# Performance work log

Measured on AMD Instinct MI355X. Metric: run time of the kernel, lower is better.

## Reference

```python
"""One layer of a hybrid autoregressive decoder trunk with parallel gated token mixers (Griffin-style merge).

Inputs:
  x    (BATCH, SEQ, D_MODEL)   residual stream
  mem  (BATCH, N_MEM, D_MODEL) fixed memory tokens, read by cross-attention
  per-layer parameters stacked along a leading DEPTH axis, plus a final RMSNorm gain.
Output:
  (BATCH, SEQ, D_MODEL) final-RMSNormed residual stream.

Layer:
  n = RMSNorm(h)
  [qA kA vA | qkvB aB bB zB | qC | gates] = n @ W_in      (one combined input projection)
  A: sliding-window (128) GQA with learned per-head sinks, NoPE, banded 128-blocks
  B: gated DeltaNet: causal depthwise conv(4)+SiLU on q/k/v, L2-normed q/k,
     per-head decay g = -exp(A_log)*softplus(a+dt_bias), beta = sigmoid(b),
     chunked (64) delta rule, gated RMSNorm with SiLU(z)
  C: 4-head cross-attention from qC into RMSNorm(mem) @ W_mem_kv (NoPE)
  merged = sum_i sigmoid(gate_i) * (y_i @ W_up_i);  h += merged @ W_out
  h += relu(RMSNorm(h) @ W1)^2 @ W2
  return RMSNorm(h)
"""
import math
import jax, jax.numpy as jnp
from jax import lax

D_MODEL = 2048
BATCH = 2
SEQ = 8192
DEPTH = 1

SWA_Q_HEADS = 16
SWA_KV_HEADS = 2
SWA_HEAD_DIM = 64
SWA_WINDOW = 128
GDN_HEADS = 4
GDN_HEAD_DIM = 128
GDN_CONV = 4
GDN_CHUNK = 64
N_MEM = 256
XA_HEADS = 4
XA_HEAD_DIM = 128
D_FF = 4 * D_MODEL
N_BRANCH = 3
RMS_EPS = 1e-6
L2_EPS = 1e-6

SWA_Q_W = SWA_Q_HEADS * SWA_HEAD_DIM
SWA_KV_W = SWA_KV_HEADS * SWA_HEAD_DIM
GDN_W = GDN_HEADS * GDN_HEAD_DIM
XA_W = XA_HEADS * XA_HEAD_DIM
IN_SPLITS = (SWA_Q_W, SWA_KV_W, SWA_KV_W, 3 * GDN_W, GDN_HEADS, GDN_HEADS, GDN_W, XA_W, N_BRANCH * D_MODEL)
IN_WIDTH = sum(IN_SPLITS)


def rms_norm(x, g):
    xf = x.astype(jnp.float32)
    y = xf * lax.rsqrt(jnp.mean(xf * xf, axis=-1, keepdims=True) + RMS_EPS)
    return (y * g.astype(jnp.float32)).astype(x.dtype)


def l2_norm(x):
    return x * lax.rsqrt(jnp.sum(x * x, axis=-1, keepdims=True) + L2_EPS)


def split_cols(t, sizes):
    idx, acc = [], 0
    for s in sizes[:-1]:
        acc += s
        idx.append(acc)
    return jnp.split(t, idx, axis=-1)


def sliding_window_attention(q, k, v, sinks):
    B, S, HQ, hd = q.shape
    HKV = k.shape[2]
    G = HQ // HKV
    W = SWA_WINDOW
    nb = S // W
    qb = q.reshape(B, nb, W, HKV, G, hd)
    kb = k.reshape(B, nb, W, HKV, hd)
    vb = v.reshape(B, nb, W, HKV, hd)

    def with_prev(t):
        prev = jnp.pad(t, ((0, 0), (1, 0), (0, 0), (0, 0), (0, 0)))[:, :-1]
        return jnp.concatenate([prev, t], axis=2)

    kc, vc = with_prev(kb), with_prev(vb)
    s = jnp.einsum('bnqhgd,bnkhd->bnhgqk', qb, kc).astype(jnp.float32) * (hd ** -0.5)
    qi = jnp.arange(W)[:, None]
    kj = jnp.arange(2 * W)[None, :]
    band = (kj > qi) & (kj <= qi + W)
    not_pad = (jnp.arange(nb)[:, None, None] > 0) | (kj >= W)[None]
    mask = band[None] & not_pad
    s = jnp.where(mask[None, :, None, None], s, -jnp.inf)
    sk = sinks.astype(jnp.float32).reshape(HKV, G)[None, None, :, :, None, None]
    m = jnp.maximum(jnp.max(s, axis=-1, keepdims=True), sk)
    p = jnp.exp(s - m)
    denom = jnp.sum(p, axis=-1, keepdims=True) + jnp.exp(sk - m)
    pr = (p / denom).astype(v.dtype)
    o = jnp.einsum('bnhgqk,bnkhd->bnqhgd', pr, vc)
    return o.reshape(B, S, HQ * hd)


def causal_depthwise_conv(x, w):
    K, C = w.shape
    return lax.conv_general_dilated(
        x, w.reshape(K, 1, C), window_strides=(1,), padding=[(K - 1, 0)],
        dimension_numbers=('NWC', 'WIO', 'NWC'), feature_group_count=C)


def chunked_gated_delta_rule(q, k, v, g, beta):
    B, S, H, dk = q.shape
    dv = v.shape[-1]
    C = GDN_CHUNK
    N = S // C

    def to_chunks(t):
        return t.reshape(B, N, C, H, -1).transpose(1, 0, 3, 2, 4)

    qc, kc, vc = to_chunks(q), to_chunks(k), to_chunks(v)
    gc = g.reshape(B, N, C, H).transpose(1, 0, 3, 2)
    bc = beta.reshape(B, N, C, H).transpose(1, 0, 3, 2)
    gcum = jnp.cumsum(gc, axis=-1)
    causal = jnp.tril(jnp.ones((C, C), dtype=bool))
    strict = jnp.tril(jnp.ones((C, C), dtype=bool), k=-1)
    decay = jnp.exp(jnp.where(causal, gcum[..., :, None] - gcum[..., None, :], -jnp.inf))
    kk = jnp.einsum('nbhcd,nbhed->nbhce', kc, kc)
    lower = jnp.where(strict, bc[..., :, None] * kk * decay, 0.0)
    a_mat = jnp.eye(C, dtype=q.dtype) + lower
    rhs = jnp.concatenate([vc * bc[..., None], kc * (bc * jnp.exp(gcum))[..., None]], axis=-1)
    sol = lax.linalg.triangular_solve(a_mat, rhs, left_side=True, lower=True, unit_diagonal=True)
    u, w = sol[..., :dv], sol[..., dv:]
    qk = jnp.einsum('nbhcd,nbhed->nbhce', qc, kc) * decay
    q_dec = qc * jnp.exp(gcum)[..., None]
    k_dec = kc * jnp.exp(gcum[..., -1:] - gcum)[..., None]
    g_last = jnp.exp(gcum[..., -1])

    def step(state, inp):
        qk_i, qd_i, kd_i, u_i, w_i, gl_i = inp
        v_new = u_i - jnp.einsum('bhcd,bhde->bhce', w_i, state)
        o = jnp.einsum('bhcd,bhde->bhce', qd_i, state) + jnp.einsum('bhce,bhef->bhcf', qk_i, v_new)
        state = state * gl_i[..., None, None] + jnp.einsum('bhcd,bhce->bhde', kd_i, v_new)
        return state, o

    state0 = jnp.zeros((B, H, dk, dv), dtype=q.dtype)
    _, o = lax.scan(step, state0, (qk, q_dec, k_dec, u, w, g_last))
    return o.transpose(1, 0, 3, 2, 4).reshape(B, S, H, dv)


def gated_deltanet(qkv, a, b, z, conv_w, a_log, dt_bias, norm_w):
    B, S, _ = qkv.shape
    H, dh = GDN_HEADS, GDN_HEAD_DIM
    f32 = jnp.float32
    qkv = jax.nn.silu(causal_depthwise_conv(qkv, conv_w))
    q, k, v = jnp.split(qkv, 3, axis=-1)
    q = l2_norm(q.reshape(B, S, H, dh).astype(f32)) * (dh ** -0.5)
    k = l2_norm(k.reshape(B, S, H, dh).astype(f32))
    v = v.reshape(B, S, H, dh).astype(f32)
    beta = jax.nn.sigmoid(b.astype(f32))
    g = -jnp.exp(a_log.astype(f32)) * jax.nn.softplus(a.astype(f32) + dt_bias.astype(f32))
    o = chunked_gated_delta_rule(q, k, v, g, beta)
    o = rms_norm(o, norm_w) * jax.nn.silu(z.reshape(B, S, H, dh).astype(f32))
    return o.reshape(B, S, H * dh).astype(qkv.dtype)


def memory_cross_attention(q, mkv):
    B, S, _ = q.shape
    q = q.reshape(B, S, XA_HEADS, XA_HEAD_DIM)
    mk, mv = jnp.split(mkv, 2, axis=-1)
    mk = mk.reshape(B, N_MEM, XA_HEADS, XA_HEAD_DIM)
    mv = mv.reshape(B, N_MEM, XA_HEADS, XA_HEAD_DIM)
    s = jnp.einsum('bshd,bmhd->bhsm', q, mk).astype(jnp.float32) * (XA_HEAD_DIM ** -0.5)
    p = jax.nn.softmax(s, axis=-1).astype(mv.dtype)
    return jnp.einsum('bhsm,bmhd->bshd', p, mv).reshape(B, S, XA_W)


def setup_inputs(seed: int = 0) -> dict:
    key = jax.random.key(seed)
    ks = jax.random.split(key, 20)
    f32 = jnp.float32
    L, D = DEPTH, D_MODEL

    def nrm(k, shape, scale):
        return jax.random.normal(k, shape, f32) * scale

    x = nrm(ks[0], (BATCH, SEQ, D), 1.0)
    mem = nrm(ks[1], (BATCH, N_MEM, D), 1.0)
    g_mix = 1.0 + nrm(ks[2], (L, D), 0.02)
    w_in = nrm(ks[3], (L, D, IN_WIDTH), D ** -0.5)
    sinks = nrm(ks[4], (L, SWA_Q_HEADS), 0.5)
    conv_w = nrm(ks[5], (L, GDN_CONV, 3 * GDN_W), GDN_CONV ** -0.5)
    a_log = jnp.log(jax.random.uniform(ks[6], (L, GDN_HEADS), f32, 1.0, 16.0))
    dt = jnp.exp(jax.random.uniform(ks[7], (L, GDN_HEADS), f32, math.log(1e-3), math.log(1e-1)))
    dt_bias = dt + jnp.log(-jnp.expm1(-dt))
    gdn_norm_w = 1.0 + nrm(ks[8], (L, GDN_HEAD_DIM), 0.02)
    g_mem = 1.0 + nrm(ks[9], (L, D), 0.02)
    w_mem_kv = nrm(ks[10], (L, D, 2 * XA_W), D ** -0.5)
    w_swa_up = nrm(ks[11], (L, SWA_Q_W, D), SWA_Q_W ** -0.5)
    w_gdn_up = nrm(ks[12], (L, GDN_W, D), GDN_W ** -0.5)
    w_xa_up = nrm(ks[13], (L, XA_W, D), XA_W ** -0.5)
    w_out = nrm(ks[14], (L, D, D), D ** -0.5)
    g_mlp = 1.0 + nrm(ks[15], (L, D), 0.02)
    w_mlp_in = nrm(ks[16], (L, D, D_FF), D ** -0.5)
    w_mlp_out = nrm(ks[17], (L, D_FF, D), D_FF ** -0.5)
    g_final = 1.0 + nrm(ks[18], (D,), 0.02)
    return {'x': x, 'mem': mem, 'g_mix': g_mix, 'w_in': w_in, 'sinks': sinks, 'conv_w': conv_w,
            'a_log': a_log, 'dt_bias': dt_bias, 'gdn_norm_w': gdn_norm_w, 'g_mem': g_mem,
            'w_mem_kv': w_mem_kv, 'w_swa_up': w_swa_up, 'w_gdn_up': w_gdn_up, 'w_xa_up': w_xa_up,
            'w_out': w_out, 'g_mlp': g_mlp, 'w_mlp_in': w_mlp_in, 'w_mlp_out': w_mlp_out,
            'g_final': g_final}


def reference(x, mem, g_mix, w_in, sinks, conv_w, a_log, dt_bias, gdn_norm_w, g_mem, w_mem_kv,
              w_swa_up, w_gdn_up, w_xa_up, w_out, g_mlp, w_mlp_in, w_mlp_out, g_final):
    B, S, D = x.shape
    h = x
    for l in range(DEPTH):
        n = rms_norm(h, g_mix[l])
        p = n @ w_in[l]
        q_a, k_a, v_a, qkv_b, a_b, b_b, z_b, q_c, gate_logits = split_cols(p, IN_SPLITS)
        y_a = sliding_window_attention(
            q_a.reshape(B, S, SWA_Q_HEADS, SWA_HEAD_DIM),
            k_a.reshape(B, S, SWA_KV_HEADS, SWA_HEAD_DIM),
            v_a.reshape(B, S, SWA_KV_HEADS, SWA_HEAD_DIM), sinks[l])
        y_b = gated_deltanet(qkv_b, a_b, b_b, z_b, conv_w[l], a_log[l], dt_bias[l], gdn_norm_w[l])
        mkv = rms_norm(mem, g_mem[l]) @ w_mem_kv[l]
        y_c = memory_cross_attention(q_c, mkv)
        g_a, g_b, g_c = jnp.split(jax.nn.sigmoid(gate_logits), N_BRANCH, axis=-1)
        merged = g_a * (y_a @ w_swa_up[l]) + g_b * (y_b @ w_gdn_up[l]) + g_c * (y_c @ w_xa_up[l])
        h = h + merged @ w_out[l]
        u = rms_norm(h, g_mlp[l]) @ w_mlp_in[l]
        h = h + jnp.square(jax.nn.relu(u)) @ w_mlp_out[l]
    return rms_norm(h, g_final)
```

## Files before the change

kernel.hip:

```cpp
#include <hip/hip_runtime.h>
#include <hip/hip_cooperative_groups.h>
#include <cstdio>
#include <cstdint>
#include <cmath>
namespace pg8 {
#define PG8_LAS __attribute__((address_space(3)))
typedef unsigned short bf16_t;
typedef short bf16x8 __attribute__((ext_vector_type(8)));
typedef float f32x4 __attribute__((ext_vector_type(4)));
typedef unsigned u32x4 __attribute__((ext_vector_type(4)));
constexpr int BM = 256, BK = 64, HALF = 128, HTB = HALF * BK * 2  , STAGE_BYTES = 8 * HTB, NXCD = 8, WGM = 8;

__host__ __device__ __forceinline__ int lds_byte(int r, int c) { const int st = (r >> 4) * 2 + (c >> 5), rr = r & 15, cc = c & 31, ob = rr * 64 + cc * 2; return st * 1024 + (ob ^ (((ob >> 9) & 1) << 5)); }
__host__ __device__ __forceinline__ void stage_rc(int b, int& R, int& C) { const int st = b / 1024, sb = b % 1024, swz = sb ^ (((sb >> 9) & 1) << 5); R = (st >> 1) * 16 + swz / 64; C = (st & 1) * 32 + (swz % 64) / 2; }
__host__ __device__ __forceinline__ int perm32(int rho) { const int n = rho >> 4, i = rho & 15; return 8 * (i >> 2) + 4 * n + (i & 3); }

struct Unit { int pm, pn; };
struct Gemm { const bf16_t* A; const bf16_t* Bt; int M, N, K; };

struct StaticOrder {
    int nM, nN, nwg, G, c;
    __host__ __device__ void init(int M, int N, int G_, int c_) { nM = M / BM; nN = N / BM; nwg = nM * nN; G = G_; c = c_; }
    __host__ __device__ bool next(int i, Unit& u) const {
        const long L = (long)i * G + c; if (L >= nwg) return false;
// ... 184 lines not shown
        if constexpr (!Epi::AFTER_DRAIN) { E(acc, cur, wr, wc, fr, fq); S.done(cur); }
        if (!has_next) break;
#pragma unroll
        for (int a = 0; a < 2; ++a)
#pragma unroll
            for (int b = 0; b < 2; ++b)
#pragma unroll
                for (int m = 0; m < 4; ++m)
#pragma unroll
                    for (int n = 0; n < 2; ++n) acc[a][b][m][n] = (f32x4){0.f, 0.f, 0.f, 0.f};
        cur = nxt; cA = nA; cB = nB; ++ui;
        if constexpr (ALIGN_EPI) { if (wr == 1) PG8_BAR; }
    }
    PG8_WAIT_V(0);
    if constexpr (!ALIGN_EPI) { if (wr == 0) PG8_BAR; }
    PG8_BAR;
    if constexpr (Epi::AFTER_DRAIN) { E.fused(acc, cur, wr, wc, fr, fq, lds, wid, lane); S.done(cur); }
#undef PG8_SA
#undef PG8_SB
#undef PG8_STAGE
#undef PG8_LDA
#undef PG8_LDB
#undef PG8_MMA
#undef PG8_WAIT_V
#undef PG8_WAIT_L
#undef PG8_BAR
#undef PG8_SCHED
}
}
#ifndef PG8_SP2
#define PG8_SP2 true
#endif
#define REP_P2 1
#define REP_SCAN 1
#define REP_P0 1
#ifndef PG8_ALIGN
#define PG8_ALIGN true
#endif
constexpr int BATCH = 2, SEQ = 8192, DM = 2048, MTOK = BATCH * SEQ, NMEM = 256, DFF = 8192;
constexpr int INW = 9992, N1 = 9984;
constexpr int C_QKVB = 0, C_ZB = 1536, C_QA = 2048, C_KA = 3072, C_VA = 3200, C_QC = 3328, C_GATE = 3840;
constexpr int O_AB = 2816;
constexpr float RMS_EPS = 1e-6f;
constexpr size_t MiB = 1u << 20;
constexpr size_t WS_CNT = 720896;
constexpr size_t WS_SSQ1 = 0, WS_SSQ2 = 65536, WS_AB = 131072, WS_GL = 655360, WS_MKV = 1 * MiB, WS_MEMN = 2 * MiB;
constexpr size_t WS_WINT = 4 * MiB, WS_WMKVT = 43 * MiB, WS_WSWAT = 47 * MiB, WS_WGDNT = 51 * MiB, WS_WXAT = 53 * MiB, WS_WOUTT = 55 * MiB;
constexpr size_t WS_P = 64 * MiB;
constexpr size_t WS_MERGED = 448 * MiB, WS_HB = 64 * MiB, WS_END = 512 * MiB;
constexpr size_t WS_GW = 376 * MiB, WS_GQD = 392 * MiB, WS_GKDT = 408 * MiB, WS_GQK = 424 * MiB, WS_GU = 432 * MiB;
constexpr size_t WS_W1T = 4 * MiB;
constexpr int NA = 2048;
constexpr size_t WS_HMID = 128 * MiB, WS_W2T = 384 * MiB;
constexpr int LDS_BYTES = 147456;

#define LAS __attribute__((address_space(3)))
typedef unsigned short bf16;
typedef short h8 __attribute__((ext_vector_type(8)));
typedef float v4f __attribute__((ext_vector_type(4)));
typedef float v16f __attribute__((ext_vector_type(16)));
typedef unsigned v4u __attribute__((ext_vector_type(4)));
typedef unsigned v2u __attribute__((ext_vector_type(2)));
#define MFMA32(a, b, c) __builtin_amdgcn_mfma_f32_32x32x16_bf16((a), (b), (c), 0, 0, 0)
__device__ __forceinline__ unsigned pk2(float lo, float hi) { return pg8::cvt_pk_bf16(lo, hi); }
__device__ __forceinline__ bf16 f2bf(float f) { return (bf16)(pk2(f, 0.f) & 0xffffu); }
__device__ __forceinline__ float bflo(unsigned w) { return __uint_as_float(w << 16); }
__device__ __forceinline__ float bfhi(unsigned w) { return __uint_as_float(w & 0xffff0000u); }
__device__ __forceinline__ int swap23(int p) { return (p & ~12) | ((p & 4) << 1) | ((p & 8) >> 1); }
__device__ __forceinline__ int crow(int r, int hi) { return (r & 3) + 8 * (r >> 2) + 4 * hi; }
__device__ __forceinline__ float wave_sum(float v) {
#pragma unroll
    for (int o = 1; o < 64; o <<= 1) v += __shfl_xor(v, o);
    return v;
}
#define LDS_BARRIER() asm volatile("s_waitcnt lgkmcnt(0)\n\ts_barrier" ::: "memory")
__device__ __forceinline__ float sigmoidf_(float x) { return __builtin_amdgcn_rcpf(1.0f + __expf(-x)); }

__device__ __forceinline__ void tr_load(float (&v)[32], const float* W, int ldw, int col0src, int kb, int nb, int lane) {
    const int k0 = 64 * kb, n0 = 32 * nb;
#pragma unroll
    for (int i = 0; i < 32; ++i) v[i] = W[(size_t)(k0 + 2 * i + (lane >> 5)) * ldw + col0src + n0 + (lane & 31)];
}
__device__ __forceinline__ void tr_store(const float (&v)[32], const float* kscale, int K, bf16* WT, LAS float* scr, int kb, int nb, int lane) {
    const int k0 = 64 * kb, n0 = 32 * nb;
#pragma unroll
    for (int i = 0; i < 32; ++i) { const int kk = 2 * i + (lane >> 5); float x = v[i]; if (kscale) x *= kscale[k0 + kk]; scr[kk * 33 + (lane & 31)] = x; }
    asm volatile("s_waitcnt lgkmcnt(0)" ::: "memory");
    const int c = lane & 7;
#pragma unroll
    for (int j = 0; j < 4; ++j) { const int n = (lane >> 3) + 8 * j; const LAS float* sp = scr + (8 * c) * 33 + n;
        v4u o; o.x = pk2(sp[0 * 33], sp[1 * 33]); o.y = pk2(sp[2 * 33], sp[3 * 33]); o.z = pk2(sp[4 * 33], sp[5 * 33]); o.w = pk2(sp[6 * 33], sp[7 * 33]);
        *(v4u*)(WT + (size_t)(n0 + n) * K + k0 + 8 * c) = o; }
    asm volatile("s_waitcnt lgkmcnt(0)" ::: "memory");
}
__device__ __forceinline__ int win_csrc(bool skip_ab, int nb) { if (!skip_ab) return 0; const int c0 = nb * 32; return (c0 < 1536) ? 1280 : (c0 < 2048) ? (2824 - 1536) : (c0 < 3328) ? -2048 : 8; }
__device__ __forceinline__ void transpose_matrix(const float* W, int ldw, int K, int N, bool skip_ab, const float* kscale, bf16* WT, LAS float* scr, int gw, int NGW, int& off, int lane) {
    const int nblk = N / 32, items = (K / 64) * nblk;
    int start = (gw - (off % NGW)); if (start < 0) start += NGW;
    off += items;
    if (start >= items) return;
    float va[32], vb[32];
    tr_load(va, W, ldw, win_csrc(skip_ab, start % nblk), start / nblk, start % nblk, lane);
    for (int it = start; it < items; it += 2 * NGW) {
        const int it1 = it + NGW, it2 = it + 2 * NGW;
        if (it1 < items) tr_load(vb, W, ldw, win_csrc(skip_ab, it1 % nblk), it1 / nblk, it1 % nblk, lane);
        tr_store(va, kscale, K, WT, scr, it / nblk, it % nblk, lane);
        if (it1 < items) {
// ... 99 lines not shown
#pragma unroll
        for (int rg = 0; rg < 4; ++rg) { v2u w; w.x = pk2(o[d][4 * rg] * inv, o[d][4 * rg + 1] * inv); w.y = pk2(o[d][4 * rg + 2] * inv, o[d][4 * rg + 3] * inv);
            *(v2u*)(Og + 32 * d + 8 * rg + 4 * hi) = w; }
}
__device__ __forceinline__ void put8T(LAS bf16* VTs, int d0, int row, v4u v) {
    VTs[(d0 + 0) * 264 + row] = (bf16)(v.x & 0xffffu); VTs[(d0 + 1) * 264 + row] = (bf16)(v.x >> 16);
    VTs[(d0 + 2) * 264 + row] = (bf16)(v.y & 0xffffu); VTs[(d0 + 3) * 264 + row] = (bf16)(v.y >> 16);
    VTs[(d0 + 4) * 264 + row] = (bf16)(v.z & 0xffffu); VTs[(d0 + 5) * 264 + row] = (bf16)(v.z >> 16);
    VTs[(d0 + 6) * 264 + row] = (bf16)(v.w & 0xffffu); VTs[(d0 + 7) * 264 + row] = (bf16)(v.w >> 16);
}
__device__ __forceinline__ void swa_unit(int unit, const bf16* P, bf16* YA, const float* sinks, LAS unsigned char* lds, int tid) {
    const int nb = unit & 63, kvh = (unit >> 6) & 1, b = unit >> 7, lane = tid & 63, wave = tid >> 6, lr = lane & 31, hi = lane >> 5;
    LAS bf16* Ks = (LAS bf16*)lds; LAS bf16* VTs = (LAS bf16*)(lds + 256 * 72 * 2);
    const long rowbase = (long)b * SEQ + nb * 128 - 128;
    const int head = kvh * 8 + wave; const float sink = sinks[head];
    h8 qA[4], qB[4];
#define SWA_LOADQ(dst, qt_) do { _Pragma("unroll") for (int s_ = 0; s_ < 4; ++s_) dst[s_] = *(const h8*)(P + ((size_t)b * SEQ + nb * 128 + (qt_) * 32 + lr) * N1 + C_QA + head * 64 + 16 * s_ + 8 * hi); } while (0)
    SWA_LOADQ(qA, 0);
#pragma unroll
    for (int i = 0; i < 4; ++i) { const int id = tid + 512 * i, row = id & 255, ch = id >> 8;
        v4u kv = (v4u){0u, 0u, 0u, 0u}, vv = (v4u){0u, 0u, 0u, 0u};
        if (nb > 0 || row >= 128) { const bf16* src = P + (size_t)(rowbase + row) * N1; kv = *(const v4u*)(src + C_KA + kvh * 64 + ch * 8); vv = *(const v4u*)(src + C_VA + kvh * 64 + ch * 8); }
        *(LAS v4u*)(Ks + row * 72 + ch * 8) = kv; put8T(VTs, ch * 8, row, vv); }
    LDS_BARRIER();
#pragma unroll 1
    for (int qp = 0; qp < 2; ++qp) { const int qt = 2 * qp; const size_t tok = (size_t)b * SEQ + nb * 128 + qt * 32;
        SWA_LOADQ(qB, qt + 1);
        attn_wave<64, true>(Ks, VTs, qA, YA + (tok + lr) * 1024 + head * 64, 1024, qt, qt + 5, qt * 32, nb > 0, 0.125f, sink, lane);
        if (qp == 0) SWA_LOADQ(qA, 2);
        attn_wave<64, true>(Ks, VTs, qB, YA + (tok + 32 + lr) * 1024 + head * 64, 1024, qt + 1, qt + 6, (qt + 1) * 32, nb > 0, 0.125f, sink, lane); }
    LDS_BARRIER();
#undef SWA_LOADQ
}
__device__ __forceinline__ void xa_unit(int unit, const bf16* P, const bf16* MKV, bf16* YC, LAS unsigned char* lds, int tid) {
    const int qblk = unit & 31, h = (unit >> 5) & 3, b = unit >> 7, lane = tid & 63, wave = tid >> 6, lr = lane & 31, hi = lane >> 5;
    LAS bf16* Ks = (LAS bf16*)lds; LAS bf16* VTs = (LAS bf16*)(lds + 256 * 136 * 2);
    const size_t tok = (size_t)b * SEQ + qblk * 256 + wave * 32;
    h8 qf[8];
#pragma unroll
    for (int s = 0; s < 8; ++s) qf[s] = *(const h8*)(P + (tok + lr) * N1 + C_QC + h * 128 + 16 * s + 8 * hi);
#pragma unroll
    for (int i = 0; i < 8; ++i) { const int id = tid + 512 * i, row = id & 255, ch = id >> 8;
        const bf16* src = MKV + (size_t)(b * NMEM + row) * 1024 + h * 128 + ch * 8;
        const v4u kv = *(const v4u*)src, vv = *(const v4u*)(src + 512);
        *(LAS v4u*)(Ks + row * 136 + ch * 8) = kv; put8T(VTs, ch * 8, row, vv); }
    LDS_BARRIER();
    attn_wave<128, false>(Ks, VTs, qf, YC + (tok + lr) * 512 + h * 128, 512, 0, 8, 0, true, 0.08838834764831845f, 0.f, lane);
    LDS_BARRIER();
}

__device__ __forceinline__ void gdn_prep_unit(int uidx, const bf16* P, const float* AB, const float* conv_w, const float* a_log, const float* dt_bias,
                                              bf16* Wg, bf16* QDg, bf16* KDTg, bf16* QKg, bf16* Ug, float* GLg, LAS unsigned char* lds, int tid) {
    const int bh = uidx >> 7, n = uidx & 127, b = bh >> 2, h = bh & 3, slot = n * 8 + bh;
    LAS float* qs = (LAS float*)lds; LAS float* ks = qs + 64 * 132; LAS float* vs = ks + 64 * 132; LAS float* Lm = vs + 64 * 132; LAS float* gc = Lm + 64 * 64; LAS float* bt = gc + 64; LAS float* eg = bt + 64; LAS float* ek = eg + 64;
    const size_t tok0 = (size_t)b * SEQ + n * 64;
    if (tid < 384) {
        const int cp = tid % 192, seg = tid / 192, which = cp >> 6, cc = (cp & 63) * 2;
        const int col = C_QKVB + which * 512 + h * 128 + cc, cw = which * 512 + h * 128 + cc;
        const float wa0 = conv_w[cw], wa1 = conv_w[1536 + cw], wa2 = conv_w[3072 + cw], wa3 = conv_w[4608 + cw];
        const float wb0 = conv_w[cw + 1], wb1 = conv_w[1536 + cw + 1], wb2 = conv_w[3072 + cw + 1], wb3 = conv_w[4608 + cw + 1];
        LAS float* dst = qs + which * (64 * 132);
        const int t0 = seg * 32;
        unsigned xw[35];
#pragma unroll
        for (int i = 0; i < 35; ++i) { const int tt = t0 - 3 + i; xw[i] = (n * 64 + tt >= 0) ? *(const unsigned*)(P + (tok0 + tt) * N1 + col) : 0u; }
#pragma unroll
        for (int i = 0; i < 32; ++i) { const int t = t0 + i;
            const float ya = wa0 * bflo(xw[i]) + wa1 * bflo(xw[i + 1]) + wa2 * bflo(xw[i + 2]) + wa3 * bflo(xw[i + 3]);
            const float yb = wb0 * bfhi(xw[i]) + wb1 * bfhi(xw[i + 1]) + wb2 * bfhi(xw[i + 2]) + wb3 * bfhi(xw[i + 3]);
            typedef float f2_t __attribute__((ext_vector_type(2))); *(LAS f2_t*)(dst + t * 132 + cc) = (f2_t){ya * sigmoidf_(ya), yb * sigmoidf_(yb)}; }
    } else if (tid < 448) {
        const int t = tid - 384;
        const float a = AB[(tok0 + t) * 8 + h], bb = AB[(tok0 + t) * 8 + 4 + h];
        const float x = a + dt_bias[h], sp = x > 20.f ? x : log1pf(expf(x));
        float g = -expf(a_log[h]) * sp;
#pragma unroll
        for (int o = 1; o < 64; o <<= 1) { const float v = __shfl_up(g, o); if (t >= o) g += v; }
        gc[t] = g; bt[t] = 1.0f / (1.0f + expf(-bb)); eg[t] = __expf(g); ek[t] = __expf(__shfl(g, 63) - g);
    }
    LDS_BARRIER();
    { const int row = tid >> 2, part = tid & 3; LAS float* base = (row < 64 ? qs : ks) + (row & 63) * 132; float ss = 0.f;
#pragma unroll
      for (int i = 0; i < 32; ++i) { const float v = base[part + 4 * i]; ss += v * v; }
      ss += __shfl_xor(ss, 1); ss += __shfl_xor(ss, 2);
      const float sc = rsqrtf(ss + 1e-6f) * (row < 64 ? 0.08838834764831845f : 1.f);
#pragma unroll
      for (int i = 0; i < 32; ++i) base[part + 4 * i] *= sc; }
    LDS_BARRIER();
    { const int ib = tid >> 4, jb = tid & 15;
      float kk[2][4], qk[2][4];
#pragma unroll
      for (int y = 0; y < 2; ++y)
#pragma unroll
          for (int x = 0; x < 4; ++x) { kk[y][x] = 0.f; qk[y][x] = 0.f; }
#pragma unroll 2
      for (int d4 = 0; d4 < 32; ++d4) {
          v4f ki[2], qi[2], kj[4];
#pragma unroll
          for (int y = 0; y < 2; ++y) { ki[y] = *(const LAS v4f*)(ks + (ib + 32 * y) * 132 + 4 * d4); qi[y] = *(const LAS v4f*)(qs + (ib + 32 * y) * 132 + 4 * d4); }
#pragma unroll
          for (int x = 0; x < 4; ++x) kj[x] = *(const LAS v4f*)(ks + (jb + 16 * x) * 132 + 4 * d4);
#pragma unroll
          for (int y = 0; y < 2; ++y)
#pragma unroll
              for (int x = 0; x < 4; ++x) { kk[y][x] += (ki[y].x * kj[x].x + ki[y].y * kj[x].y) + (ki[y].z * kj[x].z + ki[y].w * kj[x].w);
                                            qk[y][x] += (qi[y].x * kj[x].x + qi[y].y * kj[x].y) + (qi[y].z * kj[x].z + qi[y].w * kj[x].w); }
      }
#pragma unroll
      for (int y = 0; y < 2; ++y)
#pragma unroll
          for (int x = 0; x < 4; ++x) { const int i = ib + 32 * y, j = jb + 16 * x;
              const float dec = (j <= i) ? __expf(gc[i] - gc[j]) : 0.f;
              Lm[j * 64 + i] = (j < i) ? bt[i] * kk[y][x] * dec : 0.f;
              QKg[(size_t)slot * 4096 + i * 64 + swap23(j)] = f2bf(qk[y][x] * dec); }
    }
    LDS_BARRIER();
    { const float gl = gc[63];
#pragma unroll 4
      for (int i = 0; i < 16; ++i) { const int e = tid + 512 * i, row = e >> 7, d = e & 127; QDg[(size_t)slot * 8192 + e] = f2bf(qs[row * 132 + swap23(d)] * eg[row]); }
#pragma unroll 4
      for (int i = 0; i < 16; ++i) { const int e = tid + 512 * i, d = e >> 6, r = swap23(e & 63); KDTg[(size_t)slot * 8192 + e] = f2bf(ks[r * 132 + d] * ek[r]); }
      if (tid == 0) GLg[slot] = eg[63]; }
    LDS_BARRIER();
    if (tid < 256) {
        const int col = tid; const bool isv = col < 128; LAS float* src = isv ? vs + col : ks + (col - 128);
#pragma unroll 1
        for (int ib = 0; ib < 8; ++ib) {
            float r[8];
#pragma unroll
            for (int e = 0; e < 8; ++e) { const int i = 8 * ib + e; float v = src[i * 132] * bt[i]; if (!isv) v *= eg[i]; r[e] = v; }
#pragma unroll 2
            for (int j = 0; j < 8 * ib; ++j) { const float sv = src[j * 132]; const v4f l0 = *(const LAS v4f*)(Lm + j * 64 + 8 * ib), l1 = *(const LAS v4f*)(Lm + j * 64 + 8 * ib + 4);
                r[0] -= l0.x * sv; r[1] -= l0.y * sv; r[2] -= l0.z * sv; r[3] -= l0.w * sv; r[4] -= l1.x * sv; r[5] -= l1.y * sv; r[6] -= l1.z * sv; r[7] -= l1.w * sv; }
#pragma unroll
            for (int e = 1; e < 8; ++e)
#pragma unroll
                for (int f = 0; f < e; ++f) r[e] -= Lm[(8 * ib + f) * 64 + 8 * ib + e] * r[f];
#pragma unroll
            for (int e = 0; e < 8; ++e) src[(8 * ib + e) * 132] = r[e];
        }
    }
    LDS_BARRIER();
#pragma unroll
    for (int i = 0; i < 2; ++i) { const int e = tid + 512 * i, dv = e & 127, cg = e >> 7; const LAS float* sp = vs + (8 * cg) * 132 + dv;
        v4u w; w.x = pk2(sp[0], sp[132]); w.y = pk2(sp[2 * 132], sp[3 * 132]); w.z = pk2(sp[4 * 132], sp[5 * 132]); w.w = pk2(sp[6 * 132], sp[7 * 132]);
        *(v4u*)(Ug + (size_t)slot * 8192 + dv * 64 + 8 * cg) = w; }
#pragma unroll
    for (int i = 0; i < 2; ++i) { const int e8 = tid + 512 * i, row = e8 >> 4, c8 = (e8 & 15) * 8, o0 = (c8 & ~15) + 4 * ((c8 >> 3) & 1);
        const v4f x0 = *(const LAS v4f*)(ks + row * 132 + o0), x1 = *(const LAS v4f*)(ks + row * 132 + o0 + 8);
        v4u w; w.x = pk2(x0.x, x0.y); w.y = pk2(x0.z, x0.w); w.z = pk2(x1.x, x1.y); w.w = pk2(x1.z, x1.w); *(v4u*)(Wg + (size_t)slot * 8192 + row * 128 + c8) = w; }
    LDS_BARRIER();
}

__device__ __forceinline__ void wg_publish_add(unsigned* word) {
    asm volatile("s_waitcnt vmcnt(0)" ::: "memory");
    __syncthreads();
    if (threadIdx.x == 0) { __builtin_amdgcn_fence(__ATOMIC_RELEASE, "agent"); asm volatile("s_waitcnt vmcnt(0)" ::: "memory"); __hip_atomic_fetch_add(word, 1u, __ATOMIC_RELAXED, __HIP_MEMORY_SCOPE_AGENT); }
}
__device__ __forceinline__ void wave_wait_ge(unsigned* word, unsigned want) {
    while (__hip_atomic_load(word, __ATOMIC_RELAXED, __HIP_MEMORY_SCOPE_AGENT) < want) __builtin_amdgcn_s_sleep(2);
    __builtin_amdgcn_fence(__ATOMIC_ACQUIRE, "agent");
    asm volatile("s_waitcnt vmcnt(0)" ::: "memory");
}
__device__ __forceinline__ h8 pack8(const v16f& x, int j) { v4u w; w.x = pk2(x[8 * j], x[8 * j + 1]); w.y = pk2(x[8 * j + 2], x[8 * j + 3]); w.z = pk2(x[8 * j + 4], x[8 * j + 5]); w.w = pk2(x[8 * j + 6], x[8 * j + 7]); return __builtin_bit_cast(h8, w); }
__device__ __forceinline__ void gdn_scan(int bh, const bf16* P, bf16* YB, const float* norm_w, const bf16* Wg, const bf16* QDg, const bf16* KDTg, const bf16* QKg, const bf16* Ug, const float* GLg, unsigned* flags,
                                         LAS unsigned char* lds, int tid) {
    constexpr int OPB = 62464;
    const int b = bh >> 2, h = bh & 3, lane = tid & 63, wave = __builtin_amdgcn_readfirstlane(tid >> 6), lr = lane & 31, hi = lane >> 5;
    LAS bf16* Ob = (LAS bf16*)(lds + 2 * OPB);
#define SLOT(nn) ((size_t)(nn) * 8 + (size_t)bh)
    LAS float* gll = (LAS float*)(lds + 2 * OPB + 64 * 136 * 2 + 512);
    if (wave == 4) { wave_wait_ge(flags + SLOT(0), 1u); wave_wait_ge(flags + SLOT(1), 1u); wave_wait_ge(flags + SLOT(2), 1u); wave_wait_ge(flags + SLOT(3), 1u); if (lane < 4) gll[lane] = GLg[SLOT(lane)]; }
    LDS_BARRIER();
    if (wave < 4) {
        const int w = wave;
        v16f sacc[4];
#pragma unroll
        for (int t = 0; t < 4; ++t)
#pragma unroll
            for (int r = 0; r < 16; ++r) sacc[t][r] = 0.f;
        v2u uA[8], uB[8];
#define SC_LOADU(dst, nn) do { const bf16* up_ = Ug + SLOT(nn) * 8192 + (size_t)(32 * w + lr) * 64 + 4 * hi; \
        _Pragma("unroll") for (int q_ = 0; q_ < 8; ++q_) dst[q_] = *(const v2u*)(up_ + 8 * q_); } while (0)
        SC_LOADU(uA, 0); SC_LOADU(uB, 1);
        LDS_BARRIER();
#define SC_CSTEP(nn, UC) do { int n_ = (nn); asm volatile("" : "+s"(n_));     \
            LAS const bf16* Wl = (LAS const bf16*)(lds + (n_ & 1) * OPB); LAS const bf16* QDl = Wl + 64 * 136; LAS const bf16* KDTl = QDl + 64 * 136; LAS const bf16* QKl = KDTl + 128 * 72; \
            const float gl = gll[n_]; \
            h8 sB[8]; \
            _Pragma("unroll") for (int t = 0; t < 4; ++t) { sB[2 * t] = pack8(sacc[t], 0); sB[2 * t + 1] = pack8(sacc[t], 1); } \
            v16f vn[2]; \
            _Pragma("unroll") for (int mt = 0; mt < 2; ++mt) { \
                _Pragma("unroll") for (int r = 0; r < 16; ++r) vn[mt][r] = 0.f; \
                _Pragma("unroll") for (int ks = 0; ks < 8; ++ks) { const h8 a = *(const LAS h8*)(Wl + (32 * mt + lr) * 136 + 16 * ks + 8 * hi); vn[mt] = MFMA32(a, sB[ks], vn[mt]); } } \
            h8 vB[4]; \
            _Pragma("unroll") for (int mt = 0; mt < 2; ++mt) { \
                _Pragma("unroll") for (int rg = 0; rg < 4; ++rg) { const v2u uu = UC[4 * mt + rg]; \
                    vn[mt][4 * rg] = bflo(uu.x) - vn[mt][4 * rg]; vn[mt][4 * rg + 1] = bfhi(uu.x) - vn[mt][4 * rg + 1]; vn[mt][4 * rg + 2] = bflo(uu.y) - vn[mt][4 * rg + 2]; vn[mt][4 * rg + 3] = bfhi(uu.y) - vn[mt][4 * rg + 3]; } \
                vB[2 * mt] = pack8(vn[mt], 0); vB[2 * mt + 1] = pack8(vn[mt], 1); } \
            if (n_ + 2 < 128) SC_LOADU(UC, n_ + 2); \
            LDS_BARRIER();                                             \
            _Pragma("unroll") for (int mt = 0; mt < 2; ++mt) { v16f o; \
                _Pragma("unroll") for (int r = 0; r < 16; ++r) o[r] = 0.f; \
                _Pragma("unroll") for (int ks = 0; ks < 8; ++ks) { const h8 a = *(const LAS h8*)(QDl + (32 * mt + lr) * 136 + 16 * ks + 8 * hi); o = MFMA32(a, sB[ks], o); } \
                _Pragma("unroll") for (int ks = 0; ks < 4; ++ks) { const h8 a = *(const LAS h8*)(QKl + (32 * mt + lr) * 72 + 16 * ks + 8 * hi); o = MFMA32(a, vB[ks], o); } \
                _Pragma("unroll") for (int r = 0; r < 16; ++r) Ob[(32 * mt + crow(r, hi)) * 136 + 32 * w + lr] = f2bf(o[r]); } \
            _Pragma("unroll") for (int t = 0; t < 4; ++t) { \
                _Pragma("unroll") for (int r = 0; r < 16; ++r) sacc[t][r] *= gl; \
                _Pragma("unroll") for (int ks = 0; ks < 4; ++ks) { const h8 a = *(const LAS h8*)(KDTl + (32 * t + lr) * 72 + 16 * ks + 8 * hi); sacc[t] = MFMA32(a, vB[ks], sacc[t]); } } \
            LDS_BARRIER();                                             \
        } while (0)
#pragma unroll 1
        for (int n = 0; n < 128; n += 2) { SC_CSTEP(n, uA); SC_CSTEP(n + 1, uB); }
        LDS_BARRIER();
#undef SC_LOADU
#undef SC_CSTEP
    } else {
        const int t2 = tid - 256, c = t2 >> 2, q = t2 & 3;
        struct OpRegs { v4u w[4], qd[4], kdt[4], qk[2]; };
        float glv = 0.f;
        OpRegs RA, RB;
#define LDG16(base, off32) (*(const v4u*)((const char*)(base) + (unsigned)(off32)))
#define SC_LOAD(R, nn) do { const size_t ub_ = SLOT(nn) * 8192; const bf16* wb_ = Wg + ub_; const bf16* qdb_ = QDg + ub_; const bf16* kb_ = KDTg + ub_; const bf16* qkb_ = QKg + SLOT(nn) * 4096; \
        _Pragma("unroll") for (int i_ = 0; i_ < 4; ++i_) { R.w[i_] = LDG16(wb_, o16 + 4096u * i_); R.qd[i_] = LDG16(qdb_, o16 + 4096u * i_); R.kdt[i_] = LDG16(kb_, o16 + 4096u * i_); } \
        _Pragma("unroll") for (int i_ = 0; i_ < 2; ++i_) R.qk[i_] = LDG16(qkb_, o16 + 4096u * i_); } while (0)
#define SC_STORE(R, buf) do { LAS bf16* Wl_ = (LAS bf16*)(lds + (buf) * OPB); LAS bf16* QDl_ = Wl_ + 64 * 136; LAS bf16* KDTl_ = QDl_ + 64 * 136; LAS bf16* QKl_ = KDTl_ + 128 * 72; \
        _Pragma("unroll") for (int i_ = 0; i_ < 4; ++i_) { const int id_ = t2 + 256 * i_; *(LAS v4u*)(Wl_ + (id_ >> 4) * 136 + (id_ & 15) * 8) = R.w[i_]; *(LAS v4u*)(QDl_ + (id_ >> 4) * 136 + (id_ & 15) * 8) = R.qd[i_]; *(LAS v4u*)(KDTl_ + (id_ >> 3) * 72 + (id_ & 7) * 8) = R.kdt[i_]; } \
        _Pragma("unroll") for (int i_ = 0; i_ < 2; ++i_) { const int id_ = t2 + 256 * i_; *(LAS v4u*)(QKl_ + (id_ >> 3) * 72 + (id_ & 7) * 8) = R.qk[i_]; } } while (0)
        const unsigned o16 = (unsigned)t2 * 16u, yoff = ((unsigned)c * 512u + 32u * q) * 2u;
        LAS float* nwl = (LAS float*)(lds + 2 * OPB + 64 * 136 * 2);
        if (t2 < 128) nwl[t2] = norm_w[t2];
        SC_LOAD(RA, 0); SC_STORE(RA, 0); asm volatile("" ::: "memory"); SC_LOAD(RA, 1); SC_LOAD(RB, 2);
        LDS_BARRIER();
#define SC_LITER(nn, R) do { int n_ = (nn); asm volatile("" : "+s"(n_)); \
            unsigned fl_ = 1u; \
            if (wave == 4) { if (n_ >= 1 && n_ + 3 < 128 && lane == 0) gll[n_ + 3] = glv; \
                             if (n_ + 4 < 128) fl_ = __hip_atomic_load(flags + SLOT(n_ + 4), __ATOMIC_RELAXED, __HIP_MEMORY_SCOPE_AGENT); }     \
            v4u ov[4]; \
            bf16* yb_ = YB + ((size_t)b * SEQ + (size_t)(n_ - 1) * 64) * 512 + h * 128; \
            if (n_ >= 1) { _Pragma("unroll") for (int i = 0; i < 4; ++i) ov[i] = *(const LAS v4u*)(Ob + c * 136 + 32 * q + 8 * i); } \
            LDS_BARRIER();                                             \
            if (wave == 4 && n_ + 4 < 128) { while (fl_ == 0u) { __builtin_amdgcn_s_sleep(1); fl_ = __hip_atomic_load(flags + SLOT(n_ + 4), __ATOMIC_RELAXED, __HIP_MEMORY_SCOPE_AGENT); } \
                __builtin_amdgcn_fence(__ATOMIC_ACQUIRE, "agent"); glv = GLg[SLOT(n_ + 4)]; }     \
            if (n_ + 1 < 128) { SC_STORE(R, (n_ + 1) & 1); asm volatile("" ::: "memory"); if (n_ + 3 < 128) SC_LOAD(R, n_ + 3); } \
            if (n_ >= 1) { \
                float ss = 0.f; \
                _Pragma("unroll") for (int i = 0; i < 4; ++i) { const float a0 = bflo(ov[i].x), a1 = bfhi(ov[i].x), a2 = bflo(ov[i].y), a3 = bfhi(ov[i].y), a4 = bflo(ov[i].z), a5 = bfhi(ov[i].z), a6 = bflo(ov[i].w), a7 = bfhi(ov[i].w); \
                    ss += (a0 * a0 + a1 * a1) + (a2 * a2 + a3 * a3) + (a4 * a4 + a5 * a5) + (a6 * a6 + a7 * a7); } \
                ss += __shfl_xor(ss, 1); ss += __shfl_xor(ss, 2); \
                const float rstd = rsqrtf(ss * (1.f / 128.f) + RMS_EPS); \
                _Pragma("unroll") for (int i = 0; i < 4; ++i) { const v4f n0 = *(const LAS v4f*)(nwl + 32 * q + 8 * i), n1 = *(const LAS v4f*)(nwl + 32 * q + 8 * i + 4); \
                    v4u y; \
                    y.x = pk2(bflo(ov[i].x) * rstd * n0.x, bfhi(ov[i].x) * rstd * n0.y); y.y = pk2(bflo(ov[i].y) * rstd * n0.z, bfhi(ov[i].y) * rstd * n0.w); \
                    y.z = pk2(bflo(ov[i].z) * rstd * n1.x, bfhi(ov[i].z) * rstd * n1.y); y.w = pk2(bflo(ov[i].w) * rstd * n1.z, bfhi(ov[i].w) * rstd * n1.w); \
                    *(v4u*)((char*)yb_ + (yoff + 16u * i)) = y; asm volatile("" ::: "memory"); } \
            } \
            if (n_ < 128) LDS_BARRIER();                               \
        } while (0)
#pragma unroll 1
        for (int n = 0; n < 128; n += 2) { SC_LITER(n, RA); SC_LITER(n + 1, RB); }
        SC_LITER(128, RA);
#undef SC_LOAD
#undef SC_STORE
#undef SC_LITER
#undef SLOT
    }
}

#define XB_TMO      128
#define XB_XCNT(j)  (256  + 64 * (j))
#define XB_XSUB(j)  (1280 + 64 * (j))
#define XB_XGEN(j)  (2304 + 64 * (j))
#define XB_TOP      3328
#define XB_TOPGEN   3392
#define XCD_BAR_WORDS 3456
#define XB_SPIN_CAP (1u << 18)

__device__ __forceinline__ unsigned xb_ld(unsigned* p)              { return __hip_atomic_load(p, __ATOMIC_RELAXED, __HIP_MEMORY_SCOPE_AGENT); }
__device__ __forceinline__ unsigned xb_add(unsigned* p, unsigned v) { return __hip_atomic_fetch_add(p, v, __ATOMIC_RELAXED, __HIP_MEMORY_SCOPE_AGENT); }
__device__ __forceinline__ unsigned xb_xcc_id() { return (unsigned)__builtin_amdgcn_s_getreg((3 << 11) | 20) & 0xFu; }
#define XB_SPIN(cond, bar) do { unsigned _sp = 0; while (cond) { __builtin_amdgcn_s_sleep(1); \
    if ((++_sp & 255u) == 0u) { if (xb_ld(&(bar)[XB_TMO])) break; if (_sp > XB_SPIN_CAP) { atomicAdd(&(bar)[XB_TMO], 1u); break; } } } } while (0)

struct XcdBarrier {
    unsigned* bar; unsigned x;
    volatile LAS unsigned* st;
};

__device__ __forceinline__ XcdBarrier xcd_barrier_post(unsigned* bar, volatile LAS unsigned* st) {
    XcdBarrier b; b.bar = bar; b.x = xb_xcc_id(); b.st = st;
    if (threadIdx.x == 0) (void)xb_add(&bar[XB_XCNT(b.x)], 1u);
    return b;
}
__device__ __forceinline__ void xcd_barrier_complete(unsigned* bar, unsigned x, unsigned& nloc, unsigned& nx) {
// ... 198 lines not shown
```

Before: 2.225 ms.

## Double-buffer GDN output tile to drop a barrier; recompute decay exps; coalesce U layout

The GDN scan kernel now double-buffers the per-chunk output tile in LDS, so the compute waves and the store waves no longer need a barrier between producing and consuming each chunk. This raises the LDS reservation. The prep unit stops caching the exp(g) vectors in LDS and recomputes them inline. It also writes U in a fragment-ordered layout, so the scan can load it with contiguous 16-byte reads instead of strided 8-byte reads. These changes cut per-chunk synchronisation and scattered loads, at the cost of more LDS per block and some repeated exponentials.

```diff
diff --git a/kernel.hip b/kernel.hip
--- a/kernel.hip
+++ b/kernel.hip
@@ -260,7 +260,7 @@
 constexpr size_t WS_W1T = 4 * MiB;
 constexpr int NA = 2048;
 constexpr size_t WS_HMID = 128 * MiB, WS_W2T = 384 * MiB;
-constexpr int LDS_BYTES = 147456;
+constexpr int LDS_BYTES = 163840;
 
 #define LAS __attribute__((address_space(3)))
 typedef unsigned short bf16;
@@ -466,7 +466,7 @@
 __device__ __forceinline__ void gdn_prep_unit(int uidx, const bf16* P, const float* AB, const float* conv_w, const float* a_log, const float* dt_bias,
                                               bf16* Wg, bf16* QDg, bf16* KDTg, bf16* QKg, bf16* Ug, float* GLg, LAS unsigned char* lds, int tid) {
     const int bh = uidx >> 7, n = uidx & 127, b = bh >> 2, h = bh & 3, slot = n * 8 + bh;
-    LAS float* qs = (LAS float*)lds; LAS float* ks = qs + 64 * 132; LAS float* vs = ks + 64 * 132; LAS float* Lm = vs + 64 * 132; LAS float* gc = Lm + 64 * 64; LAS float* bt = gc + 64; LAS float* eg = bt + 64; LAS float* ek = eg + 64;
+    LAS float* qs = (LAS float*)lds; LAS float* ks = qs + 64 * 132; LAS float* vs = ks + 64 * 132; LAS float* Lm = vs + 64 * 132; LAS float* gc = Lm + 64 * 64; LAS float* bt = gc + 64;
     const size_t tok0 = (size_t)b * SEQ + n * 64;
     if (tid < 384) {
         const int cp = tid % 192, seg = tid / 192, which = cp >> 6, cc = (cp & 63) * 2;
@@ -490,7 +490,7 @@
         float g = -expf(a_log[h]) * sp;
 #pragma unroll
         for (int o = 1; o < 64; o <<= 1) { const float v = __shfl_up(g, o); if (t >= o) g += v; }
-        gc[t] = g; bt[t] = 1.0f / (1.0f + expf(-bb)); eg[t] = __expf(g); ek[t] = __expf(__shfl(g, 63) - g);
+        gc[t] = g; bt[t] = 1.0f / (1.0f + expf(-bb));
     }
     LDS_BARRIER();
     { const int row = tid >> 2, part = tid & 3; LAS float* base = (row < 64 ? qs : ks) + (row & 63) * 132; float ss = 0.f;
@@ -531,10 +531,10 @@
     LDS_BARRIER();
     { const float gl = gc[63];
 #pragma unroll 4
-      for (int i = 0; i < 16; ++i) { const int e = tid + 512 * i, row = e >> 7, d = e & 127; QDg[(size_t)slot * 8192 + e] = f2bf(qs[row * 132 + swap23(d)] * eg[row]); }
+      for (int i = 0; i < 16; ++i) { const int e = tid + 512 * i, row = e >> 7, d = e & 127; QDg[(size_t)slot * 8192 + e] = f2bf(qs[row * 132 + swap23(d)] * __expf(gc[row])); }
 #pragma unroll 4
-      for (int i = 0; i < 16; ++i) { const int e = tid + 512 * i, d = e >> 6, r = swap23(e & 63); KDTg[(size_t)slot * 8192 + e] = f2bf(ks[r * 132 + d] * ek[r]); }
-      if (tid == 0) GLg[slot] = eg[63]; }
+      for (int i = 0; i < 16; ++i) { const int e = tid + 512 * i, d = e >> 6, r = swap23(e & 63); KDTg[(size_t)slot * 8192 + e] = f2bf(ks[r * 132 + d] * __expf(gl - gc[r])); }
+      if (tid == 0) GLg[slot] = __expf(gl); }
     LDS_BARRIER();
     if (tid < 256) {
         const int col = tid; const bool isv = col < 128; LAS float* src = isv ? vs + col : ks + (col - 128);
@@ -542,7 +542,7 @@
         for (int ib = 0; ib < 8; ++ib) {
             float r[8];
 #pragma unroll
-            for (int e = 0; e < 8; ++e) { const int i = 8 * ib + e; float v = src[i * 132] * bt[i]; if (!isv) v *= eg[i]; r[e] = v; }
+            for (int e = 0; e < 8; ++e) { const int i = 8 * ib + e; float v = src[i * 132] * bt[i]; if (!isv) v *= __expf(gc[i]); r[e] = v; }
 #pragma unroll 2
             for (int j = 0; j < 8 * ib; ++j) { const float sv = src[j * 132]; const v4f l0 = *(const LAS v4f*)(Lm + j * 64 + 8 * ib), l1 = *(const LAS v4f*)(Lm + j * 64 + 8 * ib + 4);
                 r[0] -= l0.x * sv; r[1] -= l0.y * sv; r[2] -= l0.z * sv; r[3] -= l0.w * sv; r[4] -= l1.x * sv; r[5] -= l1.y * sv; r[6] -= l1.z * sv; r[7] -= l1.w * sv; }
@@ -556,9 +556,11 @@
     }
     LDS_BARRIER();
 #pragma unroll
-    for (int i = 0; i < 2; ++i) { const int e = tid + 512 * i, dv = e & 127, cg = e >> 7; const LAS float* sp = vs + (8 * cg) * 132 + dv;
-        v4u w; w.x = pk2(sp[0], sp[132]); w.y = pk2(sp[2 * 132], sp[3 * 132]); w.z = pk2(sp[4 * 132], sp[5 * 132]); w.w = pk2(sp[6 * 132], sp[7 * 132]);
-        *(v4u*)(Ug + (size_t)slot * 8192 + dv * 64 + 8 * cg) = w; }
+    for (int i = 0; i < 2; ++i) { const int e = tid + 512 * i, w_ = e >> 8, j_ = (e >> 6) & 3, l_ = e & 63, lr_ = l_ & 31, hi_ = l_ >> 5, dv = 32 * w_ + lr_;
+        const int c0 = 32 * (j_ >> 1) + 16 * (j_ & 1) + 4 * hi_;
+        const LAS float* sp = vs + c0 * 132 + dv;
+        v4u w; w.x = pk2(sp[0], sp[132]); w.y = pk2(sp[2 * 132], sp[3 * 132]); w.z = pk2(sp[8 * 132], sp[9 * 132]); w.w = pk2(sp[10 * 132], sp[11 * 132]);
+        *(v4u*)(Ug + (size_t)slot * 8192 + (size_t)e * 8) = w; }
 #pragma unroll
     for (int i = 0; i < 2; ++i) { const int e8 = tid + 512 * i, row = e8 >> 4, c8 = (e8 & 15) * 8, o0 = (c8 & ~15) + 4 * ((c8 >> 3) & 1);
         const v4f x0 = *(const LAS v4f*)(ks + row * 132 + o0), x1 = *(const LAS v4f*)(ks + row * 132 + o0 + 8);
@@ -583,7 +585,7 @@
     const int b = bh >> 2, h = bh & 3, lane = tid & 63, wave = __builtin_amdgcn_readfirstlane(tid >> 6), lr = lane & 31, hi = lane >> 5;
     LAS bf16* Ob = (LAS bf16*)(lds + 2 * OPB);
 #define SLOT(nn) ((size_t)(nn) * 8 + (size_t)bh)
-    LAS float* gll = (LAS float*)(lds + 2 * OPB + 64 * 136 * 2 + 512);
+    LAS float* gll = (LAS float*)(lds + 2 * OPB + 2 * 64 * 136 * 2 + 512);
     if (wave == 4) { wave_wait_ge(flags + SLOT(0), 1u); wave_wait_ge(flags + SLOT(1), 1u); wave_wait_ge(flags + SLOT(2), 1u); wave_wait_ge(flags + SLOT(3), 1u); if (lane < 4) gll[lane] = GLg[SLOT(lane)]; }
     LDS_BARRIER();
     if (wave < 4) {
@@ -593,9 +595,9 @@
         for (int t = 0; t < 4; ++t)
 #pragma unroll
             for (int r = 0; r < 16; ++r) sacc[t][r] = 0.f;
-        v2u uA[8], uB[8];
-#define SC_LOADU(dst, nn) do { const bf16* up_ = Ug + SLOT(nn) * 8192 + (size_t)(32 * w + lr) * 64 + 4 * hi; \
-        _Pragma("unroll") for (int q_ = 0; q_ < 8; ++q_) dst[q_] = *(const v2u*)(up_ + 8 * q_); } while (0)
+        v4u uA[4], uB[4];
+#define SC_LOADU(dst, nn) do { const bf16* up_ = Ug + SLOT(nn) * 8192 + (size_t)(w * 256 + lane) * 8; \
+        _Pragma("unroll") for (int q_ = 0; q_ < 4; ++q_) dst[q_] = *(const v4u*)(up_ + 512 * q_); } while (0)
         SC_LOADU(uA, 0); SC_LOADU(uB, 1);
         LDS_BARRIER();
 #define SC_CSTEP(nn, UC) do { int n_ = (nn); asm volatile("" : "+s"(n_));     \
@@ -609,16 +611,16 @@
                 _Pragma("unroll") for (int ks = 0; ks < 8; ++ks) { const h8 a = *(const LAS h8*)(Wl + (32 * mt + lr) * 136 + 16 * ks + 8 * hi); vn[mt] = MFMA32(a, sB[ks], vn[mt]); } } \
             h8 vB[4]; \
             _Pragma("unroll") for (int mt = 0; mt < 2; ++mt) { \
-                _Pragma("unroll") for (int rg = 0; rg < 4; ++rg) { const v2u uu = UC[4 * mt + rg]; \
+                _Pragma("unroll") for (int rg = 0; rg < 4; ++rg) { const v4u u4_ = UC[2 * mt + (rg >> 1)]; const v2u uu = (rg & 1) ? (v2u){u4_.z, u4_.w} : (v2u){u4_.x, u4_.y}; \
                     vn[mt][4 * rg] = bflo(uu.x) - vn[mt][4 * rg]; vn[mt][4 * rg + 1] = bfhi(uu.x) - vn[mt][4 * rg + 1]; vn[mt][4 * rg + 2] = bflo(uu.y) - vn[mt][4 * rg + 2]; vn[mt][4 * rg + 3] = bfhi(uu.y) - vn[mt][4 * rg + 3]; } \
                 vB[2 * mt] = pack8(vn[mt], 0); vB[2 * mt + 1] = pack8(vn[mt], 1); } \
             if (n_ + 2 < 128) SC_LOADU(UC, n_ + 2); \
-            LDS_BARRIER();                                             \
+            LAS bf16* ObW = Ob + (n_ & 1) * (64 * 136);                 \
             _Pragma("unroll") for (int mt = 0; mt < 2; ++mt) { v16f o; \
                 _Pragma("unroll") for (int r = 0; r < 16; ++r) o[r] = 0.f; \
                 _Pragma("unroll") for (int ks = 0; ks < 8; ++ks) { const h8 a = *(const LAS h8*)(QDl + (32 * mt + lr) * 136 + 16 * ks + 8 * hi); o = MFMA32(a, sB[ks], o); } \
                 _Pragma("unroll") for (int ks = 0; ks < 4; ++ks) { const h8 a = *(const LAS h8*)(QKl + (32 * mt + lr) * 72 + 16 * ks + 8 * hi); o = MFMA32(a, vB[ks], o); } \
-                _Pragma("unroll") for (int r = 0; r < 16; ++r) Ob[(32 * mt + crow(r, hi)) * 136 + 32 * w + lr] = f2bf(o[r]); } \
+                _Pragma("unroll") for (int r = 0; r < 16; ++r) ObW[(32 * mt + crow(r, hi)) * 136 + 32 * w + lr] = f2bf(o[r]); } \
             _Pragma("unroll") for (int t = 0; t < 4; ++t) { \
                 _Pragma("unroll") for (int r = 0; r < 16; ++r) sacc[t][r] *= gl; \
                 _Pragma("unroll") for (int ks = 0; ks < 4; ++ks) { const h8 a = *(const LAS h8*)(KDTl + (32 * t + lr) * 72 + 16 * ks + 8 * hi); sacc[t] = MFMA32(a, vB[ks], sacc[t]); } } \
@@ -642,7 +644,7 @@
         _Pragma("unroll") for (int i_ = 0; i_ < 4; ++i_) { const int id_ = t2 + 256 * i_; *(LAS v4u*)(Wl_ + (id_ >> 4) * 136 + (id_ & 15) * 8) = R.w[i_]; *(LAS v4u*)(QDl_ + (id_ >> 4) * 136 + (id_ & 15) * 8) = R.qd[i_]; *(LAS v4u*)(KDTl_ + (id_ >> 3) * 72 + (id_ & 7) * 8) = R.kdt[i_]; } \
         _Pragma("unroll") for (int i_ = 0; i_ < 2; ++i_) { const int id_ = t2 + 256 * i_; *(LAS v4u*)(QKl_ + (id_ >> 3) * 72 + (id_ & 7) * 8) = R.qk[i_]; } } while (0)
         const unsigned o16 = (unsigned)t2 * 16u, yoff = ((unsigned)c * 512u + 32u * q) * 2u;
-        LAS float* nwl = (LAS float*)(lds + 2 * OPB + 64 * 136 * 2);
+        LAS float* nwl = (LAS float*)(lds + 2 * OPB + 2 * 64 * 136 * 2);
         if (t2 < 128) nwl[t2] = norm_w[t2];
         SC_LOAD(RA, 0); SC_STORE(RA, 0); asm volatile("" ::: "memory"); SC_LOAD(RA, 1); SC_LOAD(RB, 2);
         LDS_BARRIER();
@@ -652,8 +654,8 @@
                              if (n_ + 4 < 128) fl_ = __hip_atomic_load(flags + SLOT(n_ + 4), __ATOMIC_RELAXED, __HIP_MEMORY_SCOPE_AGENT); }     \
             v4u ov[4]; \
             bf16* yb_ = YB + ((size_t)b * SEQ + (size_t)(n_ - 1) * 64) * 512 + h * 128; \
-            if (n_ >= 1) { _Pragma("unroll") for (int i = 0; i < 4; ++i) ov[i] = *(const LAS v4u*)(Ob + c * 136 + 32 * q + 8 * i); } \
-            LDS_BARRIER();                                             \
+            if (n_ >= 1) { _Pragma("unroll") for (int i = 0; i < 4; ++i) ov[i] = *(const LAS v4u*)(Ob + ((n_ - 1) & 1) * (64 * 136) + c * 136 + 32 * q + 8 * i); } \
+            if (n_ == 128) LDS_BARRIER();                              \
             if (wave == 4 && n_ + 4 < 128) { while (fl_ == 0u) { __builtin_amdgcn_s_sleep(1); fl_ = __hip_atomic_load(flags + SLOT(n_ + 4), __ATOMIC_RELAXED, __HIP_MEMORY_SCOPE_AGENT); } \
                 __builtin_amdgcn_fence(__ATOMIC_ACQUIRE, "agent"); glv = GLg[SLOT(n_ + 4)]; }     \
             if (n_ + 1 < 128) { SC_STORE(R, (n_ + 1) & 1); asm volatile("" ::: "memory"); if (n_ + 3 < 128) SC_LOAD(R, n_ + 3); } \
```

After: 2.200 ms. About the same (-1.1%).
